# Kernel optimization log

Hardware: AMD Instinct MI355X
Metric: run time of the kernel (lower is better)

Reference implementation:

```python
import jax
import jax.numpy as jnp
from jax import lax

D_MODEL = 2048
BATCH = 4
SEQ = 2048
DEPTH = 2
DEC_BATCH = 128
DEC_SEQ = 1
PAST_LEN = 16384

N_GROUPS = 4
G_WIDTH = D_MODEL // N_GROUPS
A_CONV = 3
RET_HEADS = 4
RET_DK = G_WIDTH // RET_HEADS
RET_DV = G_WIDTH // RET_HEADS
RET_CHUNK = 128
ROPE_BASE = 10000.0
RWKV_HEAD = 64
RWKV_HEADS = G_WIDTH // RWKV_HEAD
W_LORA = 64
A_LORA = 64
G_LORA = 128
SHIFT_W = 3 * G_WIDTH + W_LORA + A_LORA + G_LORA
RWKV_GN_EPS = 64e-5
D_CONV = 31
N_MEM = 256
XA_HEADS = 4
XA_HD = D_MODEL // XA_HEADS
D_FF = 4 * D_MODEL
A_COLS = 3 * G_WIDTH
B_COLS = 4 * G_WIDTH
C_COLS = SHIFT_W
D_COLS = 2 * G_WIDTH
P_IN = A_COLS + B_COLS + C_COLS + D_COLS
EPS = 1e-6


def rmsnorm(x, g):
    xf = x.astype(jnp.float32)
    y = xf * lax.rsqrt(jnp.mean(xf * xf, axis=-1, keepdims=True) + EPS)
    return (y * g.astype(jnp.float32)).astype(x.dtype)


def layernorm_lastdim(x, eps):
    xf = x.astype(jnp.float32)
    mu = jnp.mean(xf, axis=-1, keepdims=True)
    var = jnp.mean(jnp.square(xf - mu), axis=-1, keepdims=True)
    return (xf - mu) * lax.rsqrt(var + eps)


def causal_dwconv(x_ext, w):
    return lax.conv_general_dilated(x_ext, w[:, None, :].astype(x_ext.dtype), window_strides=(1,), padding='VALID', dimension_numbers=('NWC', 'WIO', 'NWC'), feature_group_count=x_ext.shape[-1])


def rotary(x, pos):
    d = x.shape[-1]
    inv = ROPE_BASE ** (-jnp.arange(0, d, 2, dtype=jnp.float32) / d)
    ang = pos.astype(jnp.float32)[:, None] * inv[None, :]
    cos = jnp.cos(ang)[None, :, None, :]
    sin = jnp.sin(ang)[None, :, None, :]
    x1, x2 = jnp.split(x.astype(jnp.float32), 2, axis=-1)
    return jnp.concatenate([x1 * cos - x2 * sin, x2 * cos + x1 * sin], axis=-1)


def retention_log_decay():
    return jnp.log1p(-jnp.exp2(-5.0 - jnp.arange(RET_HEADS, dtype=jnp.float32)))


def retention_chunk(S, qkv, lg):
    q, k, v = qkv
    L = q.shape[1]
    idx = jnp.arange(L, dtype=jnp.float32)
    diff = idx[:, None] - idx[None, :]
    dmat = jnp.where(diff[None] >= 0, jnp.exp(lg[:, None, None] * jnp.maximum(diff, 0.0)[None]), 0.0)
    scores = jnp.einsum('bihd,bjhd->bhij', q, k) * dmat[None]
    inner = jnp.einsum('bhij,bjhe->bihe', scores, v)
    q_dec = jnp.exp(lg[None, :] * (idx[:, None] + 1.0))
    cross = jnp.einsum('bihd,bhde->bihe', q, S) * q_dec[None, :, :, None]
    k_dec = jnp.exp(lg[None, :] * (L - 1.0 - idx[:, None]))
    S_new = jnp.exp(lg * L)[None, :, None, None] * S + jnp.einsum('bjhd,bjhe->bhde', k * k_dec[None, :, :, None], v)
    return S_new, inner + cross


def retention(q, k, v, S0):
    B, L, H, _ = q.shape
    C = RET_CHUNK if L % RET_CHUNK == 0 else L
    n = L // C
    def to_chunks(t):
        return t.reshape(B, n, C, H, t.shape[-1]).swapaxes(0, 1)
    lg = retention_log_decay()
    S, out = lax.scan(lambda S, c: retention_chunk(S, c, lg), S0, (to_chunks(q), to_chunks(k), to_chunks(v)))
    return out.swapaxes(0, 1).reshape(B, L, H, -1), S


def wkv7_scan(S0, r, w, k, v, kk, a):
    def step(S, inp):
        r_t, w_t, k_t, v_t, kk_t, a_t = inp
        sa = jnp.einsum('bhij,bhj->bhi', S, -kk_t)
        S = S * w_t[:, :, None, :] + sa[..., None] * (kk_t * a_t)[:, :, None, :] + v_t[..., None] * k_t[:, :, None, :]
        return S, jnp.einsum('bhij,bhj->bhi', S, r_t)
    def tm(t):
        return jnp.moveaxis(t, 1, 0)
    S, out = lax.scan(step, S0, (tm(r), tm(w), tm(k), tm(v), tm(kk), tm(a)))
    return jnp.moveaxis(out, 0, 1), S


def token_mixers(h, st, p, pos0):
    st_a, st_ret, st_shift, st_wkv, st_d = st
    B, L, _ = h.shape
    f32 = jnp.float32
    dt = h.dtype
    proj = h @ p['w_in']
    pa, pb, pc, pd = jnp.split(proj, [A_COLS, A_COLS + B_COLS, A_COLS + B_COLS + C_COLS], axis=-1)

    a_b, a_c, a_h = jnp.split(pa, 3, axis=-1)
    u = a_c * a_h
    u_ext = jnp.concatenate([st_a.astype(u.dtype), u], axis=1)
    y_a = a_b * causal_dwconv(u_ext, p['conv_a_w'])
    new_a = u_ext[:, -(A_CONV - 1):]

    q, k, v, g = jnp.split(pb, 4, axis=-1)
    pos = pos0 + jnp.arange(L)
    q = rotary(q.reshape(B, L, RET_HEADS, RET_DK), pos)
    k = rotary(k.reshape(B, L, RET_HEADS, RET_DK), pos) * (RET_DK ** -0.5)
    v = v.reshape(B, L, RET_HEADS, RET_DV).astype(f32)
    o_b, new_ret = retention(q, k, v, st_ret.astype(f32))
    y_b = jax.nn.silu(g.astype(f32)) * layernorm_lastdim(o_b, EPS).reshape(B, L, G_WIDTH)

    prev = jnp.concatenate([st_shift[:, None, :].astype(pc.dtype), pc[:, :-1]], axis=1)
    xs = pc + (prev - pc) * p['mu_c']
    new_shift = pc[:, -1]
    r, kc, vc, wl, al, gl = jnp.split(xs, [G_WIDTH, 2 * G_WIDTH, 3 * G_WIDTH, 3 * G_WIDTH + W_LORA, 3 * G_WIDTH + W_LORA + A_LORA], axis=-1)
    w = -jax.nn.softplus(-(p['w0'] + jnp.tanh(wl) @ p['w2'])) - 0.5
    decay = jnp.exp(-jnp.exp(w.astype(f32)))
    a = jax.nn.sigmoid((p['a0'] + al @ p['a2']).astype(f32))
    gate = (jax.nn.sigmoid(gl) @ p['g2']).astype(f32)
    def hs(t):
        return t.astype(f32).reshape(B, L, RWKV_HEADS, RWKV_HEAD)
    kk = hs(kc * p['k_k'])
    kk = kk / jnp.maximum(jnp.sqrt(jnp.sum(kk * kk, axis=-1, keepdims=True)), 1e-12)
    a4 = hs(a)
    k4 = hs(kc.astype(f32) * (1.0 + (a - 1.0) * p['k_a'].astype(f32)))
    r4 = hs(r)
    v4 = hs(vc)
    o_c, new_wkv = wkv7_scan(st_wkv.astype(f32), r4, hs(decay), k4, v4, kk, a4)
    o_c = layernorm_lastdim(o_c, RWKV_GN_EPS).reshape(B, L, G_WIDTH) * p['lnx_g'].astype(f32) + p['lnx_b'].astype(f32)
    bonus = jnp.sum(r4 * k4 * p['r_k'].astype(f32).reshape(RWKV_HEADS, RWKV_HEAD), axis=-1, keepdims=True) * v4
    y_c = (o_c + bonus.reshape(B, L, G_WIDTH)) * gate

    d1, d2 = jnp.split(pd, 2, axis=-1)
    u_d = d1 * jax.nn.sigmoid(d2)
    ud_ext = jnp.concatenate([st_d.astype(u_d.dtype), u_d], axis=1)
    c = causal_dwconv(ud_ext, p['conv_d_w']) + p['conv_d_b']
    c = layernorm_lastdim(c, EPS) * p['ln_d_g'].astype(f32) + p['ln_d_b'].astype(f32)
    y_d = jax.nn.silu(c)
    new_d = ud_ext[:, -(D_CONV - 1):]

    y = jnp.concatenate([y_a.astype(dt), y_b.astype(dt), y_c.astype(dt), y_d.astype(dt)], axis=-1) @ p['w_out']
    new_st = (new_a.astype(st_a.dtype), new_ret.astype(st_ret.dtype), new_shift.astype(st_shift.dtype), new_wkv.astype(st_wkv.dtype), new_d.astype(st_d.dtype))
    return y, new_st


def memory_kv(mem, p):
    B, M, _ = mem.shape
    mn = rmsnorm(mem, p['g_mem'])
    mk = (mn @ p['wk_x']).reshape(B, M, XA_HEADS, XA_HD)
    mv = (mn @ p['wv_x']).reshape(B, M, XA_HEADS, XA_HD)
    return mk, mv


def cross_attention(h, mk, mv, p):
    B, L, _ = h.shape
    q = (h @ p['wq_x']).reshape(B, L, XA_HEADS, XA_HD)
    s = jnp.einsum('blhd,bmhd->bhlm', q.astype(jnp.float32), mk.astype(jnp.float32)) * (XA_HD ** -0.5)
    pr = jax.nn.softmax(s, axis=-1)
    o = jnp.einsum('bhlm,bmhd->blhd', pr, mv.astype(jnp.float32)).reshape(B, L, D_MODEL)
    return o.astype(h.dtype) @ p['wo_x']


def trunk_layer(x, mk, mv, st, p, pos0):
    y, new_st = token_mixers(rmsnorm(x, p['g_mix']), st, p, pos0)
    x = x + y
    x = x + cross_attention(rmsnorm(x, p['g_xa']), mk, mv, p)
    hm = rmsnorm(x, p['g_mlp'])
    x = x + jnp.square(jax.nn.relu(hm @ p['w_up'])) @ p['w_down']
    return x, new_st


def setup_inputs(seed: int = 0) -> dict:
    key = jax.random.key(seed)
    ks = iter(jax.random.split(key, 48))
    def nrm(shape, scale):
        return jax.random.normal(next(ks), shape, jnp.float32) * scale
    def unif(shape, lo, hi):
        return lo + (hi - lo) * jax.random.uniform(next(ks), shape, jnp.float32)
    G = G_WIDTH
    return {
        'x_prompt': nrm((BATCH, SEQ, D_MODEL), 1.0),
        'x_sample': nrm((DEC_BATCH, DEC_SEQ, D_MODEL), 1.0),
        'mem_prompt': nrm((BATCH, N_MEM, D_MODEL), 1.0),
        'state_conv_a': nrm((DEPTH, DEC_BATCH, A_CONV - 1, G), 1.0),
        'state_ret': nrm((DEPTH, DEC_BATCH, RET_HEADS, RET_DK, RET_DV), 1.0),
        'state_shift': nrm((DEPTH, DEC_BATCH, SHIFT_W), 1.0),
        'state_wkv': nrm((DEPTH, DEC_BATCH, RWKV_HEADS, RWKV_HEAD, RWKV_HEAD), 0.5),
        'state_conv_d': nrm((DEPTH, DEC_BATCH, D_CONV - 1, G), 1.0),
        'cache_mem_k': nrm((DEPTH, DEC_BATCH, N_MEM, XA_HEADS, XA_HD), 1.0),
        'cache_mem_v': nrm((DEPTH, DEC_BATCH, N_MEM, XA_HEADS, XA_HD), 1.0),
        'g_mix': 1.0 + nrm((DEPTH, D_MODEL), 0.02),
        'w_in': nrm((DEPTH, D_MODEL, P_IN), D_MODEL ** -0.5),
        'conv_a_w': nrm((DEPTH, A_CONV, G), A_CONV ** -0.5),
        'mu_c': unif((DEPTH, SHIFT_W), 0.0, 1.0),
        'w0': unif((DEPTH, G), -6.0, -1.0),
        'w2': nrm((DEPTH, W_LORA, G), 0.5 * W_LORA ** -0.5),
        'a0': nrm((DEPTH, G), 0.1),
        'a2': nrm((DEPTH, A_LORA, G), A_LORA ** -0.5),
        'g2': nrm((DEPTH, G_LORA, G), G_LORA ** -0.5),
        'k_k': 1.0 + nrm((DEPTH, G), 0.1),
        'k_a': 1.0 + nrm((DEPTH, G), 0.1),
        'r_k': nrm((DEPTH, G), 0.1),
        'lnx_g': 1.0 + nrm((DEPTH, G), 0.02),
        'lnx_b': nrm((DEPTH, G), 0.02),
        'conv_d_w': nrm((DEPTH, D_CONV, G), D_CONV ** -0.5),
# ... rest of the reference not shown
```

## Files before the change

### kernel.hip

```cpp
#include <hip/hip_runtime.h>
#include <cstdio>
#include <cstdint>
namespace pg8 {
#define PG8_LAS __attribute__((address_space(3)))
typedef unsigned short bf16_t;
typedef short bf16x8 __attribute__((ext_vector_type(8)));
typedef float f32x4 __attribute__((ext_vector_type(4)));
typedef unsigned u32x4 __attribute__((ext_vector_type(4)));
constexpr int BM = 256, BK = 64, HALF = 128, HTB = HALF * BK * 2  , STAGE_BYTES = 8 * HTB, NXCD = 8, WGM = 8;

__host__ __device__ __forceinline__ int lds_byte(int r, int c) { const int st = (r >> 4) * 2 + (c >> 5), rr = r & 15, cc = c & 31, ob = rr * 64 + cc * 2; return st * 1024 + (ob ^ (((ob >> 9) & 1) << 5)); }
__host__ __device__ __forceinline__ void stage_rc(int b, int& R, int& C) { const int st = b / 1024, sb = b % 1024, swz = sb ^ (((sb >> 9) & 1) << 5); R = (st >> 1) * 16 + swz / 64; C = (st & 1) * 32 + (swz % 64) / 2; }
__host__ __device__ __forceinline__ int perm32(int rho) { const int n = rho >> 4, i = rho & 15; return 8 * (i >> 2) + 4 * n + (i & 3); }

struct Unit { int pm, pn; };
struct Gemm { const bf16_t* A; const bf16_t* Bt; int M, N, K, lda, ldb; size_t ksb; };

struct StaticOrder {
    int nM, nN, nwg, G, c;
    __host__ __device__ void init(int M, int N, int G_, int c_) { nM = M / BM; nN = N / BM; nwg = nM * nN; G = G_; c = c_; }
    __host__ __device__ bool next(int i, Unit& u) const {
        const long L = (long)i * G + c; if (L >= nwg) return false;
        int wgid = (int)L; { const int q = nwg / NXCD, r = nwg % NXCD, xcd = wgid % NXCD, off = wgid / NXCD; wgid = (xcd < r ? xcd * (q + 1) : r * (q + 1) + (xcd - r) * q) + off; }
        const int nig = WGM * nN, gid = wgid / nig, fm = gid * WGM, gsz = (nM - fm) < WGM ? (nM - fm) : WGM;
// ... 430 lines not shown
    f32x4 v[8]; float s = 0.f;
#pragma unroll
    for (int j = 0; j < 8; ++j) { v[j] = xr[64 * j]; s += (v[j].x * v[j].x + v[j].y * v[j].y) + (v[j].z * v[j].z + v[j].w * v[j].w); }
    const float rs = 1.0f / sqrtf(wave_sum(s) * (1.0f / DM) + 1e-6f);
    if (xcopy) {
#pragma unroll
        for (int j = 0; j < 8; ++j) ((f32x4*)xcopy + lane)[64 * j] = v[j]; }
    unsigned long long* o8 = (unsigned long long*)orow + lane;
#pragma unroll
    for (int j = 0; j < 8; ++j) o8[64 * j] = (unsigned long long)pk2(v[j].x * rs, v[j].y * rs) | ((unsigned long long)pk2(v[j].z * rs, v[j].w * rs) << 32);
}
__device__ __forceinline__ void rms_phase(const Ctx& C, const float* X, bf16* HN) {
    const int gw = C.bid * NWAVES + C.wave, NGW = C.G * NWAVES;
    f32x4 v[8], nx[8]; int m = gw;
    if (m < MT) { const f32x4* xr = (const f32x4*)(X + (size_t)m * DM) + C.lane;
#pragma unroll
        for (int j = 0; j < 8; ++j) v[j] = xr[64 * j]; }
    for (; m < MT; m += NGW) {
        const int mn = m + NGW;
        if (mn < MT) { const f32x4* xr = (const f32x4*)(X + (size_t)mn * DM) + C.lane;
#pragma unroll
            for (int j = 0; j < 8; ++j) nx[j] = xr[64 * j]; }
        float s = 0.f;
#pragma unroll
        for (int j = 0; j < 8; ++j) s += (v[j].x * v[j].x + v[j].y * v[j].y) + (v[j].z * v[j].z + v[j].w * v[j].w);
        const float rs = 1.0f / sqrtf(wave_sum(s) * (1.0f / DM) + 1e-6f);
        unsigned long long* o8 = (unsigned long long*)(HN + (size_t)m * DM) + C.lane;
#pragma unroll
        for (int j = 0; j < 8; ++j) o8[64 * j] = (unsigned long long)pk2(v[j].x * rs, v[j].y * rs) | ((unsigned long long)pk2(v[j].z * rs, v[j].w * rs) << 32);
#pragma unroll
        for (int j = 0; j < 8; ++j) v[j] = nx[j];
    }
}
__device__ __forceinline__ void fold_split_rows(const Ctx& C, float* X, const float* S) {
    const int gw = C.bid * NWAVES + C.wave, NGW = C.G * NWAVES;
    for (int r = gw; r < NS; r += NGW) { f32x4* xr = (f32x4*)(X + (size_t)(MP + r) * DM) + C.lane; const f32x4* s0 = (const f32x4*)(S + (size_t)r * DM) + C.lane; const f32x4* s1 = (const f32x4*)(S + (size_t)(NS + r) * DM) + C.lane;
#pragma unroll
        for (int j = 0; j < 8; ++j) xr[64 * j] = xr[64 * j] + (s0[64 * j] + s1[64 * j]); }
    asm volatile("s_waitcnt vmcnt(0)" ::: "memory");
}
__device__ __forceinline__ void final_norm_phase(const Ctx& C, const float* X, const float* g, float* out) {
    const int gw = C.bid * NWAVES + C.wave, NGW = C.G * NWAVES;
    for (int m = gw; m < MT; m += NGW) {
        const f32x4* xr = (const f32x4*)(X + (size_t)m * DM) + C.lane; const f32x4* gr = (const f32x4*)g + C.lane;
        f32x4 v[8]; float s = 0.f;
#pragma unroll
        for (int j = 0; j < 8; ++j) { v[j] = xr[64 * j]; s += (v[j].x * v[j].x + v[j].y * v[j].y) + (v[j].z * v[j].z + v[j].w * v[j].w); }
        const float rs = 1.0f / sqrtf(wave_sum(s) * (1.0f / DM) + 1e-6f);
        f32x4* orow = (f32x4*)(out + (size_t)m * DM) + C.lane;
#pragma unroll
        for (int j = 0; j < 8; ++j) orow[64 * j] = v[j] * rs * gr[64 * j];
    }
}
struct TDesc { const float* W; const float* gain; bf16* WT; int K, N, ldk, row_off, item; };
__device__ __forceinline__ TDesc p0_desc(const Ax& a, int it, int G) {
    constexpr int I_IN = 32 * 100, I_SQ = 32 * 32, I_UP = 32 * 128, I_DN = 128 * 32, I_L64 = 8, I_L128 = 16;
    constexpr int PER_LAYER = I_IN + 5 * I_SQ + I_UP + I_DN + 2 * I_L64 + I_L128;
    const int l = it / PER_LAYER; int r = it - l * PER_LAYER; unsigned char* wl = a.ws + WS_WL + (size_t)l * LW_STRIDE; bf16* wkv = (bf16*)(a.ws + WS_WKV);
    TDesc d; d.row_off = 0; d.gain = nullptr;
    if (r < I_IN) { d.W = a.in(I_WIN) + (size_t)l * DM * PIN; d.K = DM; d.N = PIN; d.WT = (bf16*)(wl + LW_IN); d.ldk = -PIN; d.gain = a.in(I_GMIX) + l * DM; d.item = r; return d; } r -= I_IN;
    if (r < I_SQ) { d.W = a.in(I_WOUT) + (size_t)l * DM * DM; d.K = DM; d.N = DM; d.WT = (bf16*)(wl + LW_OUT); d.ldk = -DM; d.item = r; return d; } r -= I_SQ;
    if (r < I_SQ) { d.W = a.in(I_WQ) + (size_t)l * DM * DM; d.K = DM; d.N = DM; d.WT = (bf16*)(wl + LW_Q); d.ldk = -DM; d.gain = a.in(I_GXA) + l * DM; d.item = r; return d; } r -= I_SQ;
    if (r < I_SQ) { d.W = a.in(I_WO) + (size_t)l * DM * DM; d.K = DM; d.N = DM; d.WT = (bf16*)(wl + LW_O); d.ldk = -DM; d.item = r; return d; } r -= I_SQ;
    if (r < I_SQ) { d.W = a.in(I_WK) + (size_t)l * DM * DM; d.K = DM; d.N = DM; d.WT = wkv; d.ldk = -8192; d.row_off = l * 4096; d.gain = a.in(I_GMEM) + l * DM; d.item = r; return d; } r -= I_SQ;
    if (r < I_SQ) { d.W = a.in(I_WV) + (size_t)l * DM * DM; d.K = DM; d.N = DM; d.WT = wkv; d.ldk = -8192; d.row_off = l * 4096 + 2048; d.gain = a.in(I_GMEM) + l * DM; d.item = r; return d; } r -= I_SQ;
    const bool late = (l + 1 == DEPTH) && G == 256;
    if (r < I_UP) { d.W = a.in(I_WUP) + (size_t)l * DM * DFF; d.K = DM; d.N = DFF; d.WT = (bf16*)(wl + LW_UP); d.ldk = -DFF; d.gain = a.in(I_GMLP) + l * DM; d.item = late ? -1 : r; return d; } r -= I_UP;
    if (r < I_DN) { d.W = a.in(I_WDN) + (size_t)l * DFF * DM; d.K = DFF; d.N = DM; d.WT = (bf16*)(wl + LW_DN); d.ldk = -DM; d.item = late ? -1 : r; return d; } r -= I_DN;
    if (r < I_L64) { d.W = a.in(I_W2) + (size_t)l * 64 * 512; d.K = 64; d.N = 512; d.WT = (bf16*)(wl + LW_W2); d.ldk = 64; d.item = r; return d; } r -= I_L64;
    if (r < I_L64) { d.W = a.in(I_A2) + (size_t)l * 64 * 512; d.K = 64; d.N = 512; d.WT = (bf16*)(wl + LW_A2); d.ldk = 64; d.item = r; return d; } r -= I_L64;
    d.W = a.in(I_G2) + (size_t)l * 128 * 512; d.K = 128; d.N = 512; d.WT = (bf16*)(wl + LW_G2); d.ldk = 128; d.item = r; return d;
}
__device__ __forceinline__ void p0_load(const TDesc& d, int lane, f32x4 (&v)[16], float (&g)[16]) {
    if (d.item < 0) return;
    const int nblk = d.N / 64, kb = d.item / nblk, nb = d.item - kb * nblk, k0 = 64 * kb, n0 = 64 * nb, lr = lane >> 4, lc = (lane & 15) * 4;
#pragma unroll
    for (int i = 0; i < 16; ++i) { const int kk = 4 * i + lr; g[i] = d.gain ? d.gain[k0 + kk] : 1.0f; v[i] = __builtin_nontemporal_load((const f32x4*)(d.W + (size_t)(k0 + kk) * d.N + n0 + lc)); }
}
__device__ __forceinline__ void p0_finish(const TDesc& d, LAS float* scr, int lane, const f32x4 (&v)[16], const float (&g)[16]) {
    if (d.item < 0) return;
    const int nblk = d.N / 64, kb = d.item / nblk, nb = d.item - kb * nblk, k0 = 64 * kb, n0 = 64 * nb, lr = lane >> 4, lc = (lane & 15) * 4;
#pragma unroll
    for (int i = 0; i < 16; ++i) { const int kk = 4 * i + lr; LAS float* p = scr + kk * 65 + lc; p[0] = v[i].x * g[i]; p[1] = v[i].y * g[i]; p[2] = v[i].z * g[i]; p[3] = v[i].w * g[i]; }
    LDS_WAIT(); asm volatile("" ::: "memory");
    const int c = lane & 7;
#pragma unroll
    for (int j = 0; j < 8; ++j) { const int n = (lane >> 3) + 8 * j; const LAS float* s = scr + (8 * c) * 65 + n;
        v4u o; o.x = pk2(s[0 * 65], s[1 * 65]); o.y = pk2(s[2 * 65], s[3 * 65]); o.z = pk2(s[4 * 65], s[5 * 65]); o.w = pk2(s[6 * 65], s[7 * 65]);
        if (d.ldk > 0) *(v4u*)(d.WT + (size_t)(d.row_off + n0 + n) * d.ldk + k0 + 8 * c) = o;
        else *(v4u*)(d.WT + ((size_t)kb * (size_t)(-d.ldk) + d.row_off + n0 + n) * 64 + 8 * c) = o; }
    LDS_WAIT(); asm volatile("" ::: "memory");
}
__device__ __forceinline__ void p0_prologue(const Ctx& C, const Ax& a) {
    LAS float* scr = (LAS float*)(C.lds + C.wave * 16640);
    const int gw = C.bid * NWAVES + C.wave, NGW = C.G * NWAVES;
    constexpr int I_IN = 32 * 100, I_SQ = 32 * 32, I_UP = 32 * 128, I_DN = 128 * 32, I_L64 = 8, I_L128 = 16;
    constexpr int PER_LAYER = I_IN + 5 * I_SQ + I_UP + I_DN + 2 * I_L64 + I_L128;
    TDesc cur = p0_desc(a, gw, C.G), nxt; f32x4 va[16], vb[16]; float ga[16], gb[16];
    const int NITEMS = DEPTH * PER_LAYER;
    if (gw < NITEMS) p0_load(cur, C.lane, va, ga);
    for (int it = gw; it < NITEMS; it += 2 * NGW) {
        const int it1 = it + NGW, it2 = it + 2 * NGW;
        if (it1 < NITEMS) { nxt = p0_desc(a, it1, C.G); p0_load(nxt, C.lane, vb, gb); }
        p0_finish(cur, scr, C.lane, va, ga);
        if (it1 < NITEMS) { if (it2 < NITEMS) { cur = p0_desc(a, it2, C.G); p0_load(cur, C.lane, va, ga); }
            p0_finish(nxt, scr, C.lane, vb, gb); }
    }
    { float* cs = (float*)(a.ws + WS_ROPE); const int gt = C.bid * (NWAVES * 64) + C.tid, NT = C.G * NWAVES * 64;
      for (int idx = gt; idx < 2049 * 64; idx += NT) { const int p = idx >> 6, i = idx & 63; const double pos = (p == 2048) ? 16384.0 : (double)p;
          const double inv = exp(-(double)i * (9.210340371976184 / 64.0)); double r = pos * inv; r -= 6.283185307179586 * rint(r * 0.15915494309189535);
          cs[2 * idx] = (float)cos(r); cs[2 * idx + 1] = (float)sin(r); } }
    float* XF = (float*)(a.ws + WS_XF); bf16* HN = (bf16*)(a.ws + WS_HN); bf16* MN = (bf16*)(a.ws + WS_MN);
    for (int m = gw; m < MT; m += NGW) { const float* src = (m < MP) ? a.in(I_XP) + (size_t)m * DM : a.in(I_XS) + (size_t)(m - MP) * DM; rms_row(src, HN + (size_t)m * DM, nullptr, C.lane); }
    for (int m = gw; m < MMEM; m += NGW) rms_row(a.in(I_MEM) + (size_t)m * DM, MN + (size_t)m * DM, nullptr, C.lane);
}

__device__ __forceinline__ void late_convert(const Ctx& C, const Ax& a, int l, int rank, int nrank) {
    LAS float* scr = (LAS float*)(C.lds + C.wave * 16640);
    unsigned char* wl = a.ws + WS_WL + (size_t)l * LW_STRIDE;
    constexpr int I_UP = 32 * 128, I_DN = 128 * 32;
    for (int it = rank * NWAVES + C.wave; it < I_UP + I_DN; it += nrank * NWAVES) {
        if (it < I_UP) p0_transpose_item(a.in(I_WUP) + (size_t)l * DM * DFF, DM, DFF, (bf16*)(wl + LW_UP), -DFF, 0, scr, it, C.lane, a.in(I_GMLP) + l * DM);
        else p0_transpose_item(a.in(I_WDN) + (size_t)l * DFF * DM, DFF, DM, (bf16*)(wl + LW_DN), -DM, 0, scr, it - I_UP, C.lane, nullptr); }
}
__device__ __forceinline__ void ad_prompt_item(const Ctx& C, const Ax& a, int l, int item) {
    const bf16* P = (const bf16*)(a.ws + WS_P); bf16* YC = (bf16*)(a.ws + WS_YC);
    const int b = item >> 6, t0 = (item & 63) * 32; const size_t rbase = (size_t)b * SEQ;
    LAS float* UD = (LAS float*)C.lds;
#pragma unroll 4
    for (int it = C.tid; it < 62 * 64; it += NWAVES * 64) { const int r = it >> 6, cc = it & 63, t = t0 - 30 + r;
        float u[8];
        if (t >= 0) { const bf16* pr = P + (rbase + t) * PIN + PD_ + cc * 8; float d1[8], d2[8]; unpack8(*(const v4u*)pr, d1); unpack8(*(const v4u*)(pr + 512), d2);
#pragma unroll
            for (int j = 0; j < 8; ++j) u[j] = d1[j] * sigm(d2[j]); }
        else {
#pragma unroll
            for (int j = 0; j < 8; ++j) u[j] = 0.f; }
        *(LAS f32x4*)(UD + r * 512 + cc * 8) = (f32x4){u[0], u[1], u[2], u[3]}; *(LAS f32x4*)(UD + r * 512 + cc * 8 + 4) = (f32x4){u[4], u[5], u[6], u[7]}; }
    { const float* cw = a.in(I_CAW) + (size_t)l * 3 * 512;
#pragma unroll 2
      for (int it = C.tid; it < 32 * 64; it += NWAVES * 64) { const int r = it >> 6, cc = it & 63, t = t0 + r; const bf16* pr = P + (rbase + t) * PIN + cc * 8;
        float ab[8], u0[8], u1[8], u2[8], x[8], y[8];
        unpack8(*(const v4u*)pr, ab); unpack8(*(const v4u*)(pr + 512), x); unpack8(*(const v4u*)(pr + 1024), y);
#pragma unroll
        for (int j = 0; j < 8; ++j) u2[j] = x[j] * y[j];
        if (t >= 1) { unpack8(*(const v4u*)(pr - PIN + 512), x); unpack8(*(const v4u*)(pr - PIN + 1024), y);
#pragma unroll
            for (int j = 0; j < 8; ++j) u1[j] = x[j] * y[j]; }
        else {
#pragma unroll
            for (int j = 0; j < 8; ++j) u1[j] = 0.f; }
        if (t >= 2) { unpack8(*(const v4u*)(pr - 2 * PIN + 512), x); unpack8(*(const v4u*)(pr - 2 * PIN + 1024), y);
#pragma unroll
            for (int j = 0; j < 8; ++j) u0[j] = x[j] * y[j]; }
        else {
#pragma unroll
            for (int j = 0; j < 8; ++j) u0[j] = 0.f; }
        float o[8];
#pragma unroll
        for (int j = 0; j < 8; ++j) { const int c = cc * 8 + j; o[j] = ab[j] * (cw[c] * u0[j] + cw[512 + c] * u1[j] + cw[1024 + c] * u2[j]); }
        *(v4u*)(YC + (rbase + t) * DM + cc * 8) = pack8(o);
        if (t >= SEQ - 2) { float* st = a.out + O_CAP + (((size_t)l * NB + b) * 2 + (t - (SEQ - 2))) * 512 + cc * 8; *(f32x4*)st = (f32x4){u2[0], u2[1], u2[2], u2[3]}; *(f32x4*)(st + 4) = (f32x4){u2[4], u2[5], u2[6], u2[7]}; } } }
    __syncthreads();
    const int c = C.tid;
    if (t0 == SEQ - 32) { float* st = a.out + O_CDP + ((size_t)l * NB + b) * 30 * 512 + c;
        for (int j = 0; j < 30; ++j) st[(size_t)j * 512] = UD[(32 + j) * 512 + c]; }
    float cv[32];
    { const float* cw = a.in(I_CDW) + (size_t)l * 31 * 512 + c; const float bias = a.in(I_CDB)[l * 512 + c];
#pragma unroll
      for (int hf = 0; hf < 2; ++hf) {
        float u[46];
#pragma unroll
        for (int r = 0; r < 46; ++r) u[r] = UD[(hf * 16 + r) * 512 + c];
#pragma unroll
        for (int t = 0; t < 16; ++t) cv[hf * 16 + t] = bias;
#pragma unroll
// ... 659 lines not shown
#undef XS_ACC
    *(LAS f32x4*)(part + w * 512 + 4 * lane) = o0; *(LAS f32x4*)(part + w * 512 + 256 + 4 * lane) = o1;
    __syncthreads();
    float tot = 0.f;
#pragma unroll
    for (int i = 0; i < 8; ++i) tot += red[8 + i];
    { const int d = C.tid; float s = 0.f;
#pragma unroll
      for (int i = 0; i < 8; ++i) s += part[i * 512 + d];
      O[(size_t)(MP + n) * DM + h * 512 + d] = (bf16)(pk2(s / tot, 0.f) & 0xffffu); }
    __syncthreads();
}

#ifndef PHASE_MASK
#define PHASE_MASK 0xffffffffu
#endif
#define PM(k) ((PHASE_MASK >> (k)) & 1u)
#ifndef DUP_SUB
#define DUP_SUB 0u
#endif
#define REP(k) for (int rep_ = 0; rep_ < 1 + (int)((DUP_SUB >> (k)) & 1u); ++rep_)
#ifndef DUP_MASK
#define DUP_MASK 0
#endif
#ifndef MK_ONE_LAUNCH
#define MK_ONE_LAUNCH 1
#endif
constexpr int PH_PER_LAYER = 14, NPH = 1 + DEPTH * PH_PER_LAYER;
__global__ void __launch_bounds__(NWAVES * 64, 2) fwd_kernel(Args args) {
    extern __shared__ __attribute__((aligned(16))) unsigned char lds_raw[];
    LAS unsigned char* const lds = (LAS unsigned char*)lds_raw;
    const int wave_s = __builtin_amdgcn_readfirstlane((int)threadIdx.x >> 6);
    volatile LAS unsigned* MISC = (volatile LAS unsigned*)(lds + MISC_OFF);
    for (int u = threadIdx.x; u < (LDS_BYTES - MISC_OFF) / 4; u += NWAVES * 64) ((LAS unsigned*)(lds + MISC_OFF))[u] = 0u;
    __syncthreads();
    XcdBarrier bar; bar.bar = (unsigned*)(args.ws + WS_CTL) + CW_BAR; bar.x = 0; bar.st = nullptr;
    if (MK_ONE_LAUNCH) bar = xcd_barrier_post((unsigned*)(args.ws + WS_CTL) + CW_BAR, MISC + 8);
    bar.wave = wave_s;
    const int lo = args.ph_lo, hi = args.ph_hi;
#define IN(k) (lo <= (k) && (k) < hi)
#define SEAM(k) do { if (MK_ONE_LAUNCH && IN((k) + 1)) xcd_barrier(bar); } while (0)
#define SEAM2(k) do { if (MK_ONE_LAUNCH && IN((k) + 2)) xcd_barrier(bar); } while (0)
#define PHASE_CTX const Ctx C = mk_ctx(lds, wave_s); const Ax a = mk_ax(); unsigned char* const ws = a.ws; const int G = C.G, bid = C.bid; (void)ws; (void)G; (void)bid; \
    float* const XF = (float*)(ws + WS_XF); bf16* const HN = (bf16*)(ws + WS_HN); bf16* const PBUF = (bf16*)(ws + WS_P); bf16* const YC = (bf16*)(ws + WS_YC); bf16* const QB = (bf16*)(ws + WS_Q); \
    bf16* const OB = (bf16*)(ws + WS_O); bf16* const UB = (bf16*)(ws + WS_U); (void)XF; (void)HN; (void)PBUF; (void)YC; (void)QB; (void)OB; (void)UB

    if (IN(0)) { PHASE_CTX; if (PM(0)) p0_prologue(C, a); SEAM(0); }

    for (int l = 0; l < DEPTH; ++l) {
        const int pb = 1 + l * PH_PER_LAYER;
        if (IN(pb + 0)) { PHASE_CTX; const unsigned char* wl = ws + WS_WL + (size_t)l * LW_STRIDE;
            if (PM(1)) { pg8::Gemm g{HN, (const bf16*)(wl + LW_IN), MPAD, PIN, DM, DM, 64, (size_t)PIN * 128}; pg8::StaticOrder S; S.init(MPAD, PIN, G, bid); pg8::EpiBf16A<0> E{PBUF, PIN, nullptr};
              pg8::gemm_phase<pg8::EpiBf16A<0>, pg8::StaticOrder, true, true>(lds, g, S, E, C.tid); }
            if (l + 1 == DEPTH && DEPTH > 1) { const int nfull = (MPAD / 256) * (PIN / 256) - 3 * G; if (G == 256 && bid >= nfull) { __syncthreads(); late_convert(C, a, l, bid - nfull, G - nfull); } }
            if (PM(2) && l == 0) { pg8::Gemm g{(const bf16*)(ws + WS_MN), (const bf16*)(ws + WS_WKV), MMEM, 8192, DM, DM, 64, (size_t)8192 * 128}; pg8::StaticOrder S; S.init(MMEM, 8192, G, (bid + G - (64 % G)) % G);
              pg8::EpiMemKV E{a.out + O_MKP, (bf16*)(ws + WS_MK), (bf16*)(ws + WS_MVT)};
              pg8::gemm_phase<pg8::EpiMemKV, pg8::StaticOrder, true, true>(lds, g, S, E, C.tid); }
            SEAM(pb + 0);
        }
        if (IN(pb + 1)) { PHASE_CTX;
#ifdef DEBUG_P
            { const int gt = bid * 512 + C.tid, NT = G * 512;
              for (int idx = gt + (DEBUG_P == 2 ? MP * 2048 : 0); idx < (DEBUG_P == 1 ? MP : MT) * 2048; idx += NT) { const int row = idx >> 11, c = idx & 2047; const bf16* pr = PBUF + (size_t)row * PIN;
                  float s = bf1(pr[c]) + bf1(pr[c + 2048]) + bf1(pr[c + 4096]); if (c < 256) s += bf1(pr[c + 6144]); a.out[O_YP + idx] = s; } }
#endif
            if (PM(4)) REP(4) for (int it = bid; it < 256; it += G) ad_prompt_item(C, a, l, it);
            if (PM(5)) REP(5) for (int it = bid; it < 256; it += G) ret_pass1_item(C, a, it);
            if (PM(6)) REP(6) for (int it = bid; it < 256; it += G) rwkv_prep_item(C, a, l, it);
            if (PM(6)) for (int it = bid - 64; it >= 0 && it < 4; it += G) rwkv_prep_item(C, a, l, 256 + it);
            if (PM(7)) REP(7) for (int it = G - 1 - bid; it < NS; it += G) ad_sample_item(C, a, l, it);
            if (PM(8)) REP(8) for (int it = bid * NWAVES + C.wave; it < NS * 4; it += G * NWAVES) ret_sample_witem(C, a, l, it);
            __syncthreads();
            SEAM(pb + 1);
        }
        if (IN(pb + 2)) { PHASE_CTX;
            if (PM(9)) REP(9) for (int it = bid * NWAVES + C.wave; it < 4096; it += G * NWAVES) wkv_chunk_witem(C, a, it);
            if (PM(10)) REP(10) for (int it = bid * NWAVES + C.wave; it < NS * 16; it += G * NWAVES) rwkv_sample_witem(C, a, l, it);
            if (PM(11)) ret_prefix_phase(C, a, l);
            SEAM(pb + 2);
        }
        if (IN(pb + 3)) { PHASE_CTX; const int hg = G / 2;
            if (PM(22)) REP(22) for (int it = bid; it < 128; it += (bid < hg ? hg : 1 << 20)) wkv_seq_item(C, a, l, it);
            if (PM(11)) REP(11) if (bid >= hg || G < 2) for (int it = bid - hg; it < 256; it += G - hg) ret_pass2_item(C, a, l, it);
            SEAM(pb + 3);
        }
        if (IN(pb + 4)) { PHASE_CTX;
            if (PM(12)) REP(12) rwkv_post_phase(C, a, l);
            SEAM(pb + 4);
        }
        if (IN(pb + 5)) { PHASE_CTX; const unsigned char* wl = ws + WS_WL + (size_t)l * LW_STRIDE;
            pg8::Gemm g{YC, (const bf16*)(wl + LW_OUT), MP, DM, DM, DM, 64, (size_t)DM * 128}; pg8::StaticOrder S; S.init(MP, DM, G, bid); pg8::EpiRes E{XF, DM, ((DUP_MASK >> 5) & 1) ? 0.5f : 1.0f, (l == 0 && !((DUP_MASK >> 5) & 1)) ? a.in(I_XP) : (const float*)XF};
            if (PM(15)) pg8::gemm_phase<pg8::EpiRes, pg8::StaticOrder, true, true>(lds, g, S, E, C.tid);
            if (PM(20)) sample_gemm(lds, C.tid, YC + (size_t)MP * DM, DM, (const bf16*)(wl + LW_OUT), DM, DM, DM, G, bid, SEpiRes{XF + (size_t)MP * DM, DM, ((DUP_MASK >> 5) & 1) ? 0.5f : 1.0f, (l == 0 && !((DUP_MASK >> 5) & 1)) ? a.in(I_XS) : (const float*)(XF + (size_t)MP * DM)});
            SEAM(pb + 5);
        }
        if (IN(pb + 6)) { PHASE_CTX; if (PM(21)) REP(21) rms_phase(C, XF, HN); SEAM(pb + 6);
#ifdef XBAR_PROBE
            if (MK_ONE_LAUNCH) for (int i_ = 0; i_ < XBAR_PROBE; ++i_) xcd_barrier(bar);
#endif
        }
        if (IN(pb + 7)) { PHASE_CTX; const unsigned char* wl = ws + WS_WL + (size_t)l * LW_STRIDE;
            pg8::Gemm g{HN, (const bf16*)(wl + LW_Q), MP, DM, DM, DM, 64, (size_t)DM * 128}; pg8::StaticOrder S; S.init(MP, DM, G, bid); pg8::EpiBf16A<0> E{QB, DM, nullptr};
            if (PM(16)) REP(16) pg8::gemm_phase<pg8::EpiBf16A<0>, pg8::StaticOrder, true, true>(lds, g, S, E, C.tid);
            if (PM(20)) sample_gemm(lds, C.tid, HN + (size_t)MP * DM, DM, (const bf16*)(wl + LW_Q), DM, DM, DM, G, bid, SEpiPart{(float*)(ws + WS_SPL), DM}, 2);
            SEAM(pb + 7);
        }
        if (IN(pb + 8)) { PHASE_CTX;
            if ((bid >> 3) & 1) { if (PM(14)) REP(14) for (int it = bid; it < NS * 4; it += G) xattn_sample_item(C, a, l, it); }
            if (PM(13)) REP(13) for (int it = bid; it < 256; it += G) xattn_prompt_unit(C, a, l, it);
            if (!((bid >> 3) & 1)) { if (PM(14)) REP(14) for (int it = bid; it < NS * 4; it += G) xattn_sample_item(C, a, l, it); }
            SEAM(pb + 8);
        }
        if (IN(pb + 9)) { PHASE_CTX; const unsigned char* wl = ws + WS_WL + (size_t)l * LW_STRIDE;
            pg8::Gemm g{OB, (const bf16*)(wl + LW_O), MP, DM, DM, DM, 64, (size_t)DM * 128}; pg8::StaticOrder S; S.init(MP, DM, G, bid); pg8::EpiRes E{XF, DM, ((DUP_MASK >> 9) & 1) ? 0.5f : 1.0f, XF};
            if (PM(17)) pg8::gemm_phase<pg8::EpiRes, pg8::StaticOrder, true, true>(lds, g, S, E, C.tid);
            if (PM(20)) sample_gemm(lds, C.tid, OB + (size_t)MP * DM, DM, (const bf16*)(wl + LW_O), DM, DM, DM, G, bid, SEpiRes{XF + (size_t)MP * DM, DM, ((DUP_MASK >> 9) & 1) ? 0.5f : 1.0f, XF + (size_t)MP * DM});
            SEAM(pb + 9);
        }
        if (IN(pb + 10)) { PHASE_CTX; if (PM(21)) REP(21) rms_phase(C, XF, HN); SEAM(pb + 10); }
        if (IN(pb + 11)) { PHASE_CTX; const unsigned char* wl = ws + WS_WL + (size_t)l * LW_STRIDE;
            pg8::Gemm g{HN, (const bf16*)(wl + LW_UP), MP, DFF, DM, DM, 64, (size_t)DFF * 128}; pg8::StaticOrder S; S.init(MP, DFF, G, bid); pg8::EpiBf16A<3> E{UB, LDU, nullptr};
            if (PM(18)) REP(18) pg8::gemm_phase<pg8::EpiBf16A<3>, pg8::StaticOrder, true, true>(lds, g, S, E, C.tid);
            if (PM(20)) sample_gemm(lds, C.tid, HN + (size_t)MP * DM, DM, (const bf16*)(wl + LW_UP), DFF, DFF, DM, G, bid, SEpiBf16{UB + (size_t)MP * LDU, LDU, 3, nullptr});
            SEAM(pb + 11);
        }
        if (IN(pb + 12)) { PHASE_CTX; const unsigned char* wl = ws + WS_WL + (size_t)l * LW_STRIDE;
            pg8::Gemm g{UB, (const bf16*)(wl + LW_DN), MP, DM, DFF, LDU, 64, (size_t)DM * 128}; pg8::StaticOrder S; S.init(MP, DM, G, bid); pg8::EpiRes E{XF, DM, ((DUP_MASK >> 12) & 1) ? 0.5f : 1.0f, XF};
            if (PM(19)) pg8::gemm_phase<pg8::EpiRes, pg8::StaticOrder, true, true>(lds, g, S, E, C.tid);
            if (PM(20)) sample_gemm(lds, C.tid, UB + (size_t)MP * LDU, LDU, (const bf16*)(wl + LW_DN), DM, DM, DFF, G, bid, SEpiPart{(float*)(ws + WS_SPL), DM}, 2);
            SEAM(pb + 12);
        }
        if (IN(pb + 13)) { PHASE_CTX;
            fold_split_rows(C, XF, (const float*)(ws + WS_SPL));
            if (!PM(21)) {} else if (l + 1 < DEPTH) REP(21) rms_phase(C, XF, HN); else final_norm_phase(C, XF, a.in(I_GFIN), a.out + O_YP);
            SEAM(pb + 13);
        }
    }
#undef IN
#undef SEAM
#undef SEAM2
#undef PHASE_CTX
}

extern "C" void kernel_launch(void* const* d_in, const int* in_sizes, int n_in, void* d_out, int out_size, void* d_ws, size_t ws_size, hipStream_t stream) {
    static int grid = 0;
    if (grid == 0) {
        if (n_in != NIN || (size_t)out_size != O_END || ws_size < WS_END) { fprintf(stderr, "kernel_launch: unexpected shapes (n_in %d, out %d, ws %zu); nothing launched\n", n_in, out_size, ws_size); grid = -1; return; }
        int dev = 0, cus = 0, per_cu = 0;
        if (hipGetDevice(&dev) != hipSuccess || hipDeviceGetAttribute(&cus, hipDeviceAttributeMultiprocessorCount, dev) != hipSuccess) { grid = -1; return; }
        if (hipFuncSetAttribute((const void*)fwd_kernel, hipFuncAttributeMaxDynamicSharedMemorySize, LDS_BYTES) != hipSuccess) { fprintf(stderr, "kernel_launch: hipFuncSetAttribute failed\n"); grid = -1; return; }
        if (hipOccupancyMaxActiveBlocksPerMultiprocessor(&per_cu, (const void*)fwd_kernel, NWAVES * 64, LDS_BYTES) != hipSuccess || per_cu < 1) { fprintf(stderr, "kernel_launch: occupancy query reports %d\n", per_cu); }
        (void)hipGetLastError();
        grid = cus;
    }
    if (grid < 0) return;
    if (hipMemsetAsync((char*)d_ws + WS_CTL, 0, CTL_ZERO_BYTES, stream) != hipSuccess) return;
    Args a{};
    for (int i = 0; i < NIN; ++i) a.in[i] = (const float*)d_in[i];
    a.out = (float*)d_out; a.ws = (unsigned char*)d_ws;
#if MK_ONE_LAUNCH
    a.ph_lo = 0; a.ph_hi = NPH;
    hipLaunchKernelGGL(fwd_kernel, dim3(grid), dim3(NWAVES * 64), LDS_BYTES, stream, a);
#else
// ... 9 lines not shown
```

Measured before the change: 3.030 ms.

## Split memory KV GEMM per layer and overlap late weight conversion with phases

Splits the memory K/V projection GEMM so each layer runs its half, and converts more of the layer weights late on otherwise idle blocks of the input-projection phase. The late conversion is software-pipelined like the prologue, with a macro hook for extra items. Several phases also reorder sample and prompt work across block groups (retention and RWKV sample items first on half the blocks, cross-attention interleaved in three groups) to balance load. This reduces prologue work and tail imbalance, at the cost of more scheduling complexity and per-layer dependency on correct ordering of conversions.

```diff
diff --git a/kernel.hip b/kernel.hip
--- a/kernel.hip
+++ b/kernel.hip
@@ -506,19 +506,21 @@
         for (int j = 0; j < 8; ++j) orow[64 * j] = v[j] * rs * gr[64 * j];
     }
 }
+#ifndef LATE_EXTRA
+#define LATE_EXTRA 0
+#endif
 struct TDesc { const float* W; const float* gain; bf16* WT; int K, N, ldk, row_off, item; };
 __device__ __forceinline__ TDesc p0_desc(const Ax& a, int it, int G) {
     constexpr int I_IN = 32 * 100, I_SQ = 32 * 32, I_UP = 32 * 128, I_DN = 128 * 32, I_L64 = 8, I_L128 = 16;
     constexpr int PER_LAYER = I_IN + 5 * I_SQ + I_UP + I_DN + 2 * I_L64 + I_L128;
     const int l = it / PER_LAYER; int r = it - l * PER_LAYER; unsigned char* wl = a.ws + WS_WL + (size_t)l * LW_STRIDE; bf16* wkv = (bf16*)(a.ws + WS_WKV);
-    TDesc d; d.row_off = 0; d.gain = nullptr;
+    TDesc d; d.row_off = 0; d.gain = nullptr; const bool late = G == 256 && DEPTH == 2, late1 = late && l == 1 && LATE_EXTRA;
     if (r < I_IN) { d.W = a.in(I_WIN) + (size_t)l * DM * PIN; d.K = DM; d.N = PIN; d.WT = (bf16*)(wl + LW_IN); d.ldk = -PIN; d.gain = a.in(I_GMIX) + l * DM; d.item = r; return d; } r -= I_IN;
-    if (r < I_SQ) { d.W = a.in(I_WOUT) + (size_t)l * DM * DM; d.K = DM; d.N = DM; d.WT = (bf16*)(wl + LW_OUT); d.ldk = -DM; d.item = r; return d; } r -= I_SQ;
-    if (r < I_SQ) { d.W = a.in(I_WQ) + (size_t)l * DM * DM; d.K = DM; d.N = DM; d.WT = (bf16*)(wl + LW_Q); d.ldk = -DM; d.gain = a.in(I_GXA) + l * DM; d.item = r; return d; } r -= I_SQ;
-    if (r < I_SQ) { d.W = a.in(I_WO) + (size_t)l * DM * DM; d.K = DM; d.N = DM; d.WT = (bf16*)(wl + LW_O); d.ldk = -DM; d.item = r; return d; } r -= I_SQ;
-    if (r < I_SQ) { d.W = a.in(I_WK) + (size_t)l * DM * DM; d.K = DM; d.N = DM; d.WT = wkv; d.ldk = -8192; d.row_off = l * 4096; d.gain = a.in(I_GMEM) + l * DM; d.item = r; return d; } r -= I_SQ;
-    if (r < I_SQ) { d.W = a.in(I_WV) + (size_t)l * DM * DM; d.K = DM; d.N = DM; d.WT = wkv; d.ldk = -8192; d.row_off = l * 4096 + 2048; d.gain = a.in(I_GMEM) + l * DM; d.item = r; return d; } r -= I_SQ;
-    const bool late = (l + 1 == DEPTH) && G == 256;
+    if (r < I_SQ) { d.W = a.in(I_WOUT) + (size_t)l * DM * DM; d.K = DM; d.N = DM; d.WT = (bf16*)(wl + LW_OUT); d.ldk = -DM; d.item = late1 ? -1 : r; return d; } r -= I_SQ;
+    if (r < I_SQ) { d.W = a.in(I_WQ) + (size_t)l * DM * DM; d.K = DM; d.N = DM; d.WT = (bf16*)(wl + LW_Q); d.ldk = -DM; d.gain = a.in(I_GXA) + l * DM; d.item = late1 ? -1 : r; return d; } r -= I_SQ;
+    if (r < I_SQ) { d.W = a.in(I_WO) + (size_t)l * DM * DM; d.K = DM; d.N = DM; d.WT = (bf16*)(wl + LW_O); d.ldk = -DM; d.item = late1 ? -1 : r; return d; } r -= I_SQ;
+    if (r < I_SQ) { d.W = a.in(I_WK) + (size_t)l * DM * DM; d.K = DM; d.N = DM; d.WT = wkv; d.ldk = -8192; d.row_off = l * 4096; d.gain = a.in(I_GMEM) + l * DM; d.item = late1 ? -1 : r; return d; } r -= I_SQ;
+    if (r < I_SQ) { d.W = a.in(I_WV) + (size_t)l * DM * DM; d.K = DM; d.N = DM; d.WT = wkv; d.ldk = -8192; d.row_off = l * 4096 + 2048; d.gain = a.in(I_GMEM) + l * DM; d.item = late1 ? -1 : r; return d; } r -= I_SQ;
     if (r < I_UP) { d.W = a.in(I_WUP) + (size_t)l * DM * DFF; d.K = DM; d.N = DFF; d.WT = (bf16*)(wl + LW_UP); d.ldk = -DFF; d.gain = a.in(I_GMLP) + l * DM; d.item = late ? -1 : r; return d; } r -= I_UP;
     if (r < I_DN) { d.W = a.in(I_WDN) + (size_t)l * DFF * DM; d.K = DFF; d.N = DM; d.WT = (bf16*)(wl + LW_DN); d.ldk = -DM; d.item = late ? -1 : r; return d; } r -= I_DN;
     if (r < I_L64) { d.W = a.in(I_W2) + (size_t)l * 64 * 512; d.K = 64; d.N = 512; d.WT = (bf16*)(wl + LW_W2); d.ldk = 64; d.item = r; return d; } r -= I_L64;
@@ -569,13 +571,33 @@
     for (int m = gw; m < MMEM; m += NGW) rms_row(a.in(I_MEM) + (size_t)m * DM, MN + (size_t)m * DM, nullptr, C.lane);
 }
 
+__device__ __forceinline__ TDesc lc_desc(const Ax& a, int l, int it) {
+    constexpr int I_UP = 32 * 128, I_DN = 128 * 32, I_SQ = 32 * 32;
+    unsigned char* wl = a.ws + WS_WL + (size_t)l * LW_STRIDE; TDesc d; d.row_off = 0; d.gain = nullptr;
+    if (it < I_UP) { d.W = a.in(I_WUP) + (size_t)l * DM * DFF; d.K = DM; d.N = DFF; d.WT = (bf16*)(wl + LW_UP); d.ldk = -DFF; d.gain = a.in(I_GMLP) + l * DM; d.item = it; return d; }
+    int r = it - I_UP;
+    if (r < I_DN) { d.W = a.in(I_WDN) + (size_t)l * DFF * DM; d.K = DFF; d.N = DM; d.WT = (bf16*)(wl + LW_DN); d.ldk = -DM; d.item = r; return d; } r -= I_DN;
+    d.K = DM; d.N = DM; d.item = r & (I_SQ - 1); const int q = r >> 10;
+    if (l == 0) { const int l1 = 1; d.W = a.in(q == 0 ? I_WK : I_WV) + (size_t)l1 * DM * DM; d.WT = (bf16*)(a.ws + WS_WKV); d.ldk = -8192; d.row_off = l1 * 4096 + q * 2048; d.gain = a.in(I_GMEM) + l1 * DM; return d; }
+    d.ldk = -DM;
+    if (q == 0) { d.W = a.in(I_WOUT) + (size_t)l * DM * DM; d.WT = (bf16*)(wl + LW_OUT); }
+    else if (q == 1) { d.W = a.in(I_WQ) + (size_t)l * DM * DM; d.WT = (bf16*)(wl + LW_Q); d.gain = a.in(I_GXA) + l * DM; }
+    else { d.W = a.in(I_WO) + (size_t)l * DM * DM; d.WT = (bf16*)(wl + LW_O); }
+    return d;
+}
 __device__ __forceinline__ void late_convert(const Ctx& C, const Ax& a, int l, int rank, int nrank) {
     LAS float* scr = (LAS float*)(C.lds + C.wave * 16640);
-    unsigned char* wl = a.ws + WS_WL + (size_t)l * LW_STRIDE;
-    constexpr int I_UP = 32 * 128, I_DN = 128 * 32;
-    for (int it = rank * NWAVES + C.wave; it < I_UP + I_DN; it += nrank * NWAVES) {
-        if (it < I_UP) p0_transpose_item(a.in(I_WUP) + (size_t)l * DM * DFF, DM, DFF, (bf16*)(wl + LW_UP), -DFF, 0, scr, it, C.lane, a.in(I_GMLP) + l * DM);
-        else p0_transpose_item(a.in(I_WDN) + (size_t)l * DFF * DM, DFF, DM, (bf16*)(wl + LW_DN), -DM, 0, scr, it - I_UP, C.lane, nullptr); }
+    const int NITEMS = 32 * 128 + 128 * 32 + (LATE_EXTRA ? (l == 0 ? 2 : 3) * 1024 : 0);
+    const int gw = rank * NWAVES + C.wave, NGW = nrank * NWAVES;
+    TDesc cur, nxt; f32x4 va[16], vb[16]; float ga[16], gb[16];
+    if (gw < NITEMS) { cur = lc_desc(a, l, gw); p0_load(cur, C.lane, va, ga); }
+    for (int it = gw; it < NITEMS; it += 2 * NGW) {
+        const int it1 = it + NGW, it2 = it + 2 * NGW;
+        if (it1 < NITEMS) { nxt = lc_desc(a, l, it1); p0_load(nxt, C.lane, vb, gb); }
+        p0_finish(cur, scr, C.lane, va, ga);
+        if (it1 < NITEMS) { if (it2 < NITEMS) { cur = lc_desc(a, l, it2); p0_load(cur, C.lane, va, ga); }
+            p0_finish(nxt, scr, C.lane, vb, gb); }
+    }
 }
 __device__ __forceinline__ void ad_prompt_item(const Ctx& C, const Ax& a, int l, int item) {
     const bf16* P = (const bf16*)(a.ws + WS_P); bf16* YC = (bf16*)(a.ws + WS_YC);
@@ -1341,9 +1363,10 @@
         if (IN(pb + 0)) { PHASE_CTX; const unsigned char* wl = ws + WS_WL + (size_t)l * LW_STRIDE;
             if (PM(1)) { pg8::Gemm g{HN, (const bf16*)(wl + LW_IN), MPAD, PIN, DM, DM, 64, (size_t)PIN * 128}; pg8::StaticOrder S; S.init(MPAD, PIN, G, bid); pg8::EpiBf16A<0> E{PBUF, PIN, nullptr};
               pg8::gemm_phase<pg8::EpiBf16A<0>, pg8::StaticOrder, true, true>(lds, g, S, E, C.tid); }
-            if (l + 1 == DEPTH && DEPTH > 1) { const int nfull = (MPAD / 256) * (PIN / 256) - 3 * G; if (G == 256 && bid >= nfull) { __syncthreads(); late_convert(C, a, l, bid - nfull, G - nfull); } }
-            if (PM(2) && l == 0) { pg8::Gemm g{(const bf16*)(ws + WS_MN), (const bf16*)(ws + WS_WKV), MMEM, 8192, DM, DM, 64, (size_t)8192 * 128}; pg8::StaticOrder S; S.init(MMEM, 8192, G, (bid + G - (64 % G)) % G);
-              pg8::EpiMemKV E{a.out + O_MKP, (bf16*)(ws + WS_MK), (bf16*)(ws + WS_MVT)};
+            if (G == 256) { const int nfull = (MPAD / 256) * (PIN / 256) - 3 * G;
+                if ((bid >= nfull && bid < 64) || bid >= 128) { __syncthreads(); late_convert(C, a, l, bid < 64 ? bid - nfull : bid - 128 + (64 - nfull), (64 - nfull) + (G - 128)); } }
+            if (PM(2)) { pg8::Gemm g{(const bf16*)(ws + WS_MN), (const bf16*)(ws + WS_WKV) + (size_t)l * 4096 * 64, MMEM, 4096, DM, DM, 64, (size_t)8192 * 128}; pg8::StaticOrder S; S.init(MMEM, 4096, G, (bid + G - (64 % G)) % G);
+              pg8::EpiMemKV E{a.out + O_MKP + (size_t)l * MMEM * DM, (bf16*)(ws + WS_MK) + (size_t)l * MMEM * DM, (bf16*)(ws + WS_MVT) + (size_t)l * MMEM * DM};
               pg8::gemm_phase<pg8::EpiMemKV, pg8::StaticOrder, true, true>(lds, g, S, E, C.tid); }
             SEAM(pb + 0);
         }
@@ -1353,18 +1376,20 @@
               for (int idx = gt + (DEBUG_P == 2 ? MP * 2048 : 0); idx < (DEBUG_P == 1 ? MP : MT) * 2048; idx += NT) { const int row = idx >> 11, c = idx & 2047; const bf16* pr = PBUF + (size_t)row * PIN;
                   float s = bf1(pr[c]) + bf1(pr[c + 2048]) + bf1(pr[c + 4096]); if (c < 256) s += bf1(pr[c + 6144]); a.out[O_YP + idx] = s; } }
 #endif
+            if ((bid >> 3) & 1) { if (PM(8)) REP(8) for (int it = bid * NWAVES + C.wave; it < NS * 4; it += G * NWAVES) ret_sample_witem(C, a, l, it); __syncthreads(); }
             if (PM(4)) REP(4) for (int it = bid; it < 256; it += G) ad_prompt_item(C, a, l, it);
             if (PM(5)) REP(5) for (int it = bid; it < 256; it += G) ret_pass1_item(C, a, it);
             if (PM(6)) REP(6) for (int it = bid; it < 256; it += G) rwkv_prep_item(C, a, l, it);
             if (PM(6)) for (int it = bid - 64; it >= 0 && it < 4; it += G) rwkv_prep_item(C, a, l, 256 + it);
             if (PM(7)) REP(7) for (int it = G - 1 - bid; it < NS; it += G) ad_sample_item(C, a, l, it);
-            if (PM(8)) REP(8) for (int it = bid * NWAVES + C.wave; it < NS * 4; it += G * NWAVES) ret_sample_witem(C, a, l, it);
+            if (!((bid >> 3) & 1)) { if (PM(8)) REP(8) for (int it = bid * NWAVES + C.wave; it < NS * 4; it += G * NWAVES) ret_sample_witem(C, a, l, it); }
             __syncthreads();
             SEAM(pb + 1);
         }
         if (IN(pb + 2)) { PHASE_CTX;
+            if ((bid >> 3) & 1) { if (PM(10)) REP(10) for (int it = bid * NWAVES + C.wave; it < NS * 16; it += G * NWAVES) rwkv_sample_witem(C, a, l, it); }
             if (PM(9)) REP(9) for (int it = bid * NWAVES + C.wave; it < 4096; it += G * NWAVES) wkv_chunk_witem(C, a, it);
-            if (PM(10)) REP(10) for (int it = bid * NWAVES + C.wave; it < NS * 16; it += G * NWAVES) rwkv_sample_witem(C, a, l, it);
+            if (!((bid >> 3) & 1)) { if (PM(10)) REP(10) for (int it = bid * NWAVES + C.wave; it < NS * 16; it += G * NWAVES) rwkv_sample_witem(C, a, l, it); }
             if (PM(11)) ret_prefix_phase(C, a, l);
             SEAM(pb + 2);
         }
@@ -1395,9 +1420,12 @@
             SEAM(pb + 7);
         }
         if (IN(pb + 8)) { PHASE_CTX;
-            if ((bid >> 3) & 1) { if (PM(14)) REP(14) for (int it = bid; it < NS * 4; it += G) xattn_sample_item(C, a, l, it); }
-            if (PM(13)) REP(13) for (int it = bid; it < 256; it += G) xattn_prompt_unit(C, a, l, it);
-            if (!((bid >> 3) & 1)) { if (PM(14)) REP(14) for (int it = bid; it < NS * 4; it += G) xattn_sample_item(C, a, l, it); }
+            { const int g3 = (bid >> 3) % 3;
+              if (g3 == 0) { if (PM(13)) REP(13) for (int it = bid; it < 256; it += G) xattn_prompt_unit(C, a, l, it); }
+              if (PM(14)) REP(14) for (int it = bid; it < NS * 4; it += 2 * G) xattn_sample_item(C, a, l, it);
+              if (g3 == 1) { if (PM(13)) REP(13) for (int it = bid; it < 256; it += G) xattn_prompt_unit(C, a, l, it); }
+              if (PM(14)) REP(14) for (int it = bid + G; it < NS * 4; it += 2 * G) xattn_sample_item(C, a, l, it);
+              if (g3 == 2) { if (PM(13)) REP(13) for (int it = bid; it < 256; it += G) xattn_prompt_unit(C, a, l, it); } }
             SEAM(pb + 8);
         }
         if (IN(pb + 9)) { PHASE_CTX; const unsigned char* wl = ws + WS_WL + (size_t)l * LW_STRIDE;
```

After: 3.026 ms. Within noise of the previous version (-0.1%).
